# Kernel tuning notes

Hardware: AMD Instinct MI355X
Metric: run time of the kernel (lower is better)

## Reference

```python
import math
import jax, jax.numpy as jnp
from jax import lax

D_MODEL = 1024
BATCH = 32
SEQ = 2048
DEPTH = 1

CTX_LEN = 256
GRID_W = 64
S5_WIDTH = 512
S5_GROUP = 16
S5_GROUPS = S5_WIDTH // S5_GROUP
S5_STATE = 64
RW_WIDTH = D_MODEL - S5_WIDTH
RW_HEAD = 64
RW_HEADS = RW_WIDTH // RW_HEAD
RW_DECAY_LORA = 32
RW_AAA_LORA = 32
RW_GATE_LORA = 96
RW_COLS = 3 * RW_WIDTH + RW_DECAY_LORA + RW_AAA_LORA + RW_GATE_LORA
IN_COLS = S5_WIDTH + RW_COLS
PEER_HEADS = 8
PEER_NKEYS = 128
PEER_EXPERTS = PEER_NKEYS * PEER_NKEYS
PEER_QDIM = 256
PEER_HALF = PEER_QDIM // 2
PEER_TOPK = 16
PEER_BLOCK = 128
NORM_EPS = 1e-6
GN_EPS = 64e-5


F32 = jnp.float32


def rmsnorm(x, g):
    xf = x.astype(F32)
    y = xf * lax.rsqrt(jnp.mean(xf * xf, axis=-1, keepdims=True) + NORM_EPS)
    return y.astype(x.dtype) * g


def modulate(h, shift, scale):
    return h * (1 + scale) + shift


def s5_discretize(a_re, a_im, log_dt, b_re, b_im):
    a_re, a_im = a_re.astype(F32), a_im.astype(F32)
    b_re, b_im = b_re.astype(F32), b_im.astype(F32)
    dt = jnp.exp(log_dt.astype(F32))[:, None]
    mag = jnp.exp(dt * a_re)
    ab_re, ab_im = mag * jnp.cos(dt * a_im), mag * jnp.sin(dt * a_im)
    nr, ni = ab_re - 1.0, ab_im
    den = a_re * a_re + a_im * a_im
    cf_re = (nr * a_re + ni * a_im) / den
    cf_im = (ni * a_re - nr * a_im) / den
    bb_re = cf_re[..., None] * b_re - cf_im[..., None] * b_im
    bb_im = cf_re[..., None] * b_im + cf_im[..., None] * b_re
    return ab_re, ab_im, bb_re, bb_im


def _complex_affine_combine(e1, e2):
    a1r, a1i, b1r, b1i = e1
    a2r, a2i, b2r, b2i = e2
    return (a2r * a1r - a2i * a1i, a2r * a1i + a2i * a1r,
            a2r * b1r - a2i * b1i + b2r, a2r * b1i + a2i * b1r + b2i)


def s5_scan(u, disc, h0):
    ab_re, ab_im, bb_re, bb_im = disc
    bn, length, _ = u.shape
    uf = u.astype(F32).reshape(bn, length, S5_GROUPS, S5_GROUP)
    bu_re = jnp.einsum('blgh,gph->blgp', uf, bb_re)
    bu_im = jnp.einsum('blgh,gph->blgp', uf, bb_im)
    if h0 is not None:
        h0_re, h0_im = h0
        bu_re = bu_re.at[:, 0].add(ab_re * h0_re - ab_im * h0_im)
        bu_im = bu_im.at[:, 0].add(ab_re * h0_im + ab_im * h0_re)
    a_re = jnp.broadcast_to(ab_re, (1, length) + ab_re.shape)
    a_im = jnp.broadcast_to(ab_im, (1, length) + ab_im.shape)
    _, _, h_re, h_im = lax.associative_scan(_complex_affine_combine, (a_re, a_im, bu_re, bu_im), axis=1)
    return h_re, h_im


def s5_readout(h, c_re, c_im):
    h_re, h_im = h
    y = (jnp.einsum('blgp,ghp->blgh', h_re, c_re.astype(F32))
         - jnp.einsum('blgp,ghp->blgh', h_im, c_im.astype(F32)))
    return y.reshape(y.shape[0], y.shape[1], S5_WIDTH)


def s5_glu(y, w, b):
    y1 = jax.nn.gelu(y, approximate=False)
    return y1 * jax.nn.sigmoid(y1 @ w + b)


def s5_mixer(u_ctx, u_lat, p, need_ctx):
    y_lat = p['s5_d'] * u_lat
    y_ctx = p['s5_d'] * u_ctx if need_ctx else None
    for d in range(2):
        disc = s5_discretize(p['s5_a_re'][d], p['s5_a_im'][d], p['s5_log_dt'][d],
                             p['s5_b_re'][d], p['s5_b_im'][d])
        flip = (lambda t: jnp.flip(t, axis=1)) if d == 1 else (lambda t: t)
        hc = s5_scan(flip(u_ctx), disc, None)
        hl = s5_scan(flip(u_lat), disc, (hc[0][:, -1], hc[1][:, -1]))
        y_lat = y_lat + flip(s5_readout(hl, p['s5_c_re'][d], p['s5_c_im'][d]))
        if need_ctx:
            y_ctx = y_ctx + flip(s5_readout(hc, p['s5_c_re'][d], p['s5_c_im'][d]))
    out_lat = s5_glu(y_lat, p['s5_w_glu'], p['s5_b_glu']).astype(u_lat.dtype)
    out_ctx = s5_glu(y_ctx, p['s5_w_glu'], p['s5_b_glu']).astype(u_ctx.dtype) if need_ctx else None
    return out_lat, out_ctx


def shift_grid(z, rows):
    bn, length, ch = z.shape
    zg = z.reshape(bn, rows, GRID_W, ch)
    left = jnp.pad(zg[:, :, :-1], ((0, 0), (0, 0), (1, 0), (0, 0)))
    right = jnp.pad(zg[:, :, 1:], ((0, 0), (0, 0), (0, 1), (0, 0)))
    up = jnp.pad(zg[:, :-1], ((0, 0), (1, 0), (0, 0), (0, 0)))
    down = jnp.pad(zg[:, 1:], ((0, 0), (0, 1), (0, 0), (0, 0)))
    sel = jnp.arange(ch) % 4
    out = jnp.where(sel == 0, left, jnp.where(sel == 1, right, jnp.where(sel == 2, up, down)))
    return out.reshape(bn, length, ch)


def shift_seq(z):
    prev = jnp.pad(z[:, :-1], ((0, 0), (1, 0), (0, 0)))
    nxt = jnp.pad(z[:, 1:], ((0, 0), (0, 1), (0, 0)))
    return jnp.where(jnp.arange(z.shape[-1]) % 2 == 0, prev, nxt)


def _heads(t):
    return t.reshape(t.shape[0], t.shape[1], RW_HEADS, RW_HEAD).astype(F32)


def rwkv_streams(z, shifted, p):
    z = z + (shifted - z) * p['rw_mu']
    cuts = [RW_WIDTH, 2 * RW_WIDTH, 3 * RW_WIDTH, 3 * RW_WIDTH + RW_DECAY_LORA,
            3 * RW_WIDTH + RW_DECAY_LORA + RW_AAA_LORA]
    r, k, v, wl, al, gl = jnp.split(z, cuts, axis=-1)
    g = jax.nn.sigmoid(gl) @ p['rw_w_g2']
    kk = _heads(k * p['rw_k_k'])
    kk = kk * lax.rsqrt(jnp.sum(kk * kk, axis=-1, keepdims=True) + 1e-12)
    return {'r': _heads(r), 'k': k, 'v': _heads(v), 'wl': wl, 'al': al, 'g': g, 'kk': kk}


def rwkv_direction(st, p, d):
    w = -jax.nn.softplus(-(p['rw_w0'][d] + jnp.tanh(st['wl']) @ p['rw_w_w2'][d])) - 0.5
    decay = jnp.exp(-jnp.exp(w.astype(F32)))
    a = jax.nn.sigmoid(p['rw_a0'][d] + st['al'] @ p['rw_w_a2'][d])
    kd = _heads(st['k'] * (1 + (a - 1) * p['rw_k_a']))
    bonus = jnp.sum(st['r'] * kd * p['rw_r_k'].astype(F32), axis=-1, keepdims=True) * st['v']
    tm = lambda t: jnp.moveaxis(t, 1, 0)
    xs = (tm(st['r']), tm(_heads(decay)), tm(kd), tm(st['v']), tm(st['kk']), tm(_heads(a)))
    return xs, bonus


def rwkv_scan(xs, s0, reverse):
    def step(s, inp):
        r, w, k, v, kk, a = inp
        sa = jnp.einsum('bhvk,bhk->bhv', s, -kk)
        s = s * w[:, :, None, :] + sa[..., None] * (kk * a)[:, :, None, :] + v[..., None] * k[:, :, None, :]
        return s, jnp.einsum('bhvk,bhk->bhv', s, r)
    return lax.scan(step, s0, xs, reverse=reverse)


def rwkv_output(ys_f, ys_b, bonus, g, p, dtype):
    y = jnp.moveaxis(ys_f + ys_b, 0, 1)
    mu = jnp.mean(y, axis=-1, keepdims=True)
    var = jnp.mean(jnp.square(y - mu), axis=-1, keepdims=True)
    yn = ((y - mu) * lax.rsqrt(var + GN_EPS) * p['rw_ln_w'].reshape(RW_HEADS, RW_HEAD).astype(F32)
          + p['rw_ln_b'].reshape(RW_HEADS, RW_HEAD).astype(F32))
    out = (yn + bonus).reshape(y.shape[0], y.shape[1], RW_WIDTH) * g
    return out.astype(dtype)


def rwkv7_mixer(z_ctx, z_lat, rows, p, need_ctx):
    st_c = rwkv_streams(z_ctx, shift_seq(z_ctx), p)
    st_l = rwkv_streams(z_lat, shift_grid(z_lat, rows), p)
    s0 = jnp.zeros((z_lat.shape[0], RW_HEADS, RW_HEAD, RW_HEAD), F32)
    ys_l, ys_c, bon_l, bon_c = [], [], [], []
    for d in range(2):
        xs_c, b_c = rwkv_direction(st_c, p, d)
        xs_l, b_l = rwkv_direction(st_l, p, d)
        s_ctx, y_c = rwkv_scan(xs_c, s0, d == 1)
        _, y_l = rwkv_scan(xs_l, s_ctx, d == 1)
        ys_l.append(y_l); bon_l.append(b_l); ys_c.append(y_c); bon_c.append(b_c)
    out_lat = rwkv_output(ys_l[0], ys_l[1], bon_l[0] + bon_l[1], st_l['g'], p, z_lat.dtype)
    out_ctx = rwkv_output(ys_c[0], ys_c[1], bon_c[0] + bon_c[1], st_c['g'], p, z_ctx.dtype) if need_ctx else None
    return out_lat, out_ctx


def peer_ffn(h, p):
    bn, length, dm = h.shape
    w_q, keys, u_tab, v_tab = p['peer_w_q'], p['peer_keys'], p['peer_u'], p['peer_v']

    def block(hb):
        q = (hb @ w_q).reshape(PEER_BLOCK, PEER_HEADS, 2, PEER_HALF)
        s = jnp.einsum('thcd,hcnd->thcn', q, keys)
        s1, i1 = lax.top_k(s[:, :, 0], PEER_TOPK)
        s2, i2 = lax.top_k(s[:, :, 1], PEER_TOPK)
        cand_s = (s1[..., :, None] + s2[..., None, :]).reshape(PEER_BLOCK, PEER_HEADS, PEER_TOPK * PEER_TOPK)
        cand_i = (i1[..., :, None] * PEER_NKEYS + i2[..., None, :]).reshape(PEER_BLOCK, PEER_HEADS, PEER_TOPK * PEER_TOPK)
        best_s, pos = lax.top_k(cand_s, PEER_TOPK)
        idx = jnp.take_along_axis(cand_i, pos, axis=-1)
        gate = jax.nn.softmax(best_s.astype(F32), axis=-1)
        u = jnp.take(u_tab, idx, axis=0)
        act = jax.nn.gelu(jnp.einsum('td,thkd->thk', hb, u).astype(F32), approximate=False)
        v = jnp.take(v_tab, idx, axis=0)
        return jnp.einsum('thk,thkd->td', (gate * act).astype(hb.dtype), v)

    out = lax.map(block, h.reshape(-1, PEER_BLOCK, dm))
    return out.reshape(bn, length, dm).astype(h.dtype)


def hybrid_layer(h, hc, c, c_ctx, p, rows, update_ctx):
    mod = jax.nn.silu(c) @ p['w_ada'] + p['b_ada']
    mod_c = jax.nn.silu(c_ctx) @ p['w_ada'] + p['b_ada']
    sh1, sc1, g1, sh2, sc2, g2 = jnp.split(mod[:, None, :], 6, axis=-1)
    csh1, csc1, cg1, csh2, csc2, cg2 = jnp.split(mod_c, 6, axis=-1)

    hn = modulate(rmsnorm(h, p['norm1_g']), sh1, sc1)
    hcn = modulate(rmsnorm(hc, p['norm1_g']), csh1, csc1)
    proj = hn @ p['w_in']
    proj_c = hcn @ p['w_in']
    s5_l, s5_c = s5_mixer(proj_c[..., :S5_WIDTH], proj[..., :S5_WIDTH], p, update_ctx)
    rw_l, rw_c = rwkv7_mixer(proj_c[..., S5_WIDTH:], proj[..., S5_WIDTH:], rows, p, update_ctx)
    h = h + g1 * (jnp.concatenate([s5_l, rw_l], axis=-1) @ p['w_out'])
    h = h + g2 * peer_ffn(modulate(rmsnorm(h, p['norm2_g']), sh2, sc2), p)
    if update_ctx:
# ... rest of the reference not shown
```

## Files before the change

kernel.hip:

```cpp
#include <hip/hip_runtime.h>
#include <hip/hip_cooperative_groups.h>
#include <stdint.h>
#include <stdio.h>
namespace cg = cooperative_groups;

#ifndef MEGA
#define MEGA 1
#endif

typedef unsigned short u16;
using bf16x8 = __attribute__((ext_vector_type(8))) short;
using f32x4 = __attribute__((ext_vector_type(4))) float;
using u32x4 = __attribute__((ext_vector_type(4))) unsigned;

#define DM 1024
#define NLAT 65536
#define NCTX 8192
#define NTOK 73728
#define INC 2208
#define INCP 2304
#define NTHREADS 512
#define LDS_BYTES 131072

struct P {
  const float *x, *c, *ctx, *c_ctx, *w_ada, *b_ada, *norm1_g, *norm2_g, *w_in, *s5_a_re, *s5_a_im, *s5_log_dt,
      *s5_b_re, *s5_b_im, *s5_c_re, *s5_c_im, *s5_d, *s5_w_glu, *s5_b_glu, *rw_mu, *rw_w0, *rw_w_w2, *rw_a0, *rw_w_a2,
      *rw_w_g2, *rw_k_k, *rw_k_a, *rw_r_k, *rw_ln_w, *rw_ln_b, *w_out, *peer_w_q, *peer_keys, *peer_u, *peer_v, *norm_f_g;
  float* out;
  float* mod;
  u16 *win_t, *wout_t, *wq_t, *wglu_t, *wg2_t, *keys;
  unsigned char *utab, *vtab;
  float *usc, *vsc;
  float *s5ab, *s5bb;
  u16* s5ct;
  u16 *hn, *proj, *ys5f, *ys5b, *yrwf, *yrwb;
  float* bsc;
  u16* sg;
  int* idx;
  float* gate;
};

__device__ __forceinline__ u16 f2bf(float f) {
  unsigned u = __float_as_uint(f);
  u += 0x7fffu + ((u >> 16) & 1u);
  return (u16)(u >> 16);
}
__device__ __forceinline__ float bf2f(u16 h) { return __uint_as_float(((unsigned)h) << 16); }
__device__ __forceinline__ unsigned pack2(float a, float b) { return (unsigned)f2bf(a) | ((unsigned)f2bf(b) << 16); }
__device__ __forceinline__ float bflo(unsigned u) { return __uint_as_float(u << 16); }
__device__ __forceinline__ float bfhi(unsigned u) { return __uint_as_float(u & 0xffff0000u); }
__device__ __forceinline__ float wave_sum(float v) {
#pragma unroll
  for (int m = 32; m >= 1; m >>= 1) v += __shfl_xor(v, m, 64);
  return v;
}
__device__ __forceinline__ float gelu_exact(float x) { return 0.5f * x * (1.f + erff(x * 0.70710678118654752f)); }
__device__ __forceinline__ float sigmoidf(float x) { return 1.f / (1.f + __expf(-x)); }


typedef float v2f __attribute__((ext_vector_type(2)));
__device__ __forceinline__ float dpp_add(float v, const int ctrl, const int rmask) {
  int m;
  switch (ctrl) {
    case 0: m = __builtin_amdgcn_update_dpp(0, __float_as_int(v), 0xB1, 0xf, 0xf, true); break;
    case 1: m = __builtin_amdgcn_update_dpp(0, __float_as_int(v), 0x4E, 0xf, 0xf, true); break;
    case 2: m = __builtin_amdgcn_update_dpp(0, __float_as_int(v), 0x141, 0xf, 0xf, true); break;
    case 3: m = __builtin_amdgcn_update_dpp(0, __float_as_int(v), 0x140, 0xf, 0xf, true); break;
    case 4: m = __builtin_amdgcn_update_dpp(0, __float_as_int(v), 0x142, 0xa, 0xf, false); break;
    default: m = __builtin_amdgcn_update_dpp(0, __float_as_int(v), 0x143, 0xc, 0xf, false); break;
  }
  return v + __int_as_float(m);
}
__device__ __forceinline__ float wave_sum_u(float v) {
  v = dpp_add(v, 0, 0); v = dpp_add(v, 1, 0); v = dpp_add(v, 2, 0); v = dpp_add(v, 3, 0);
  v = dpp_add(v, 4, 0); v = dpp_add(v, 5, 0);
  return __int_as_float(__builtin_amdgcn_readlane(__float_as_int(v), 63));
}
__device__ __forceinline__ void convert_fp8_rows(const float* __restrict__ src, unsigned char* __restrict__ dst, float* __restrict__ sc,
                                                 int nrows, int bid, int nb) {
  const int wid = threadIdx.x >> 6, lane = threadIdx.x & 63;
  for (int row = bid * 8 + wid; row < nrows; row += nb * 8) {
    float4 v[4];
    float am = 0.f;
#pragma unroll
    for (int q = 0; q < 4; ++q) {
      v[q] = *(const float4*)(src + (size_t)row * 1024 + lane * 16 + q * 4);
      am = fmaxf(am, fmaxf(fmaxf(fabsf(v[q].x), fabsf(v[q].y)), fmaxf(fabsf(v[q].z), fabsf(v[q].w))));
    }
#pragma unroll
    for (int m = 32; m >= 1; m >>= 1) am = fmaxf(am, __shfl_xor(am, m, 64));
    float scl = am > 0.f ? 448.f / am : 1.f;
    unsigned o[4];
#pragma unroll
    for (int q = 0; q < 4; ++q) {
      int w = 0;
      w = __builtin_amdgcn_cvt_pk_fp8_f32(v[q].x * scl, v[q].y * scl, w, false);
      w = __builtin_amdgcn_cvt_pk_fp8_f32(v[q].z * scl, v[q].w * scl, w, true);
      o[q] = (unsigned)w;
    }
    *(uint4*)(dst + (size_t)row * 1024 + lane * 16) = make_uint4(o[0], o[1], o[2], o[3]);
    if (lane == 0) sc[row] = am > 0.f ? am / 448.f : 1.f;
  }
}

__device__ __forceinline__ void transpose_tiles(const float* __restrict__ src, int K, int N, u16* __restrict__ dst, int Kd, int Npad,
                                char* smem, int bid, int nb) {
  float* tile = (float*)smem;
  const int tid = threadIdx.x;
  const int nkt = Kd / 64, nnt = Npad / 64;
  for (int t = bid; t < nkt * nnt; t += nb) {
    int kt = t % nkt, nt = t / nkt;
    int k0 = kt * 64, n0 = nt * 64;
    __syncthreads();
#pragma unroll
    for (int it = 0; it < 8; ++it) {
      int i = (tid >> 6) + it * 8, j = tid & 63;
      int k = k0 + i, n = n0 + j;
      tile[i * 65 + j] = (k < K && n < N) ? src[(size_t)k * N + n] : 0.f;
    }
    __syncthreads();
    int n = tid >> 3, kc = (tid & 7) * 8;
    uint4 o;
    o.x = pack2(tile[(kc + 0) * 65 + n], tile[(kc + 1) * 65 + n]);
    o.y = pack2(tile[(kc + 2) * 65 + n], tile[(kc + 3) * 65 + n]);
    o.z = pack2(tile[(kc + 4) * 65 + n], tile[(kc + 5) * 65 + n]);
    o.w = pack2(tile[(kc + 6) * 65 + n], tile[(kc + 7) * 65 + n]);
    *(uint4*)(dst + (size_t)(n0 + n) * Kd + k0 + kc) = o;
  }
}

__device__ __forceinline__ void convert_bf16(const float* __restrict__ src, u16* __restrict__ dst, size_t n8, int bid, int nb) {
  for (size_t i = (size_t)bid * NTHREADS + threadIdx.x; i < n8; i += (size_t)nb * NTHREADS) {
    float4 a = *(const float4*)(src + i * 8), b = *(const float4*)(src + i * 8 + 4);
    uint4 o;
    o.x = pack2(a.x, a.y); o.y = pack2(a.z, a.w); o.z = pack2(b.x, b.y); o.w = pack2(b.z, b.w);
    *(uint4*)(dst + i * 8) = o;
  }
}

__device__ __forceinline__ void ph_prep(const P& p, char* smem, int bid, int nb) {
  const int tid = threadIdx.x;
  {
    float* sc = (float*)smem;
    float* red = (float*)(smem + 33 * 128 * 4);
    for (int item = bid; item < 96; item += nb) {
      const int j0 = item * 64, kg = tid >> 6, col = tid & 63;
      float acc[33];
#pragma unroll
      for (int b = 0; b < 33; ++b) acc[b] = 0.f;
      for (int ch = 0; ch < 8; ++ch) {
        __syncthreads();
        for (int e = tid; e < 33 * 128; e += NTHREADS) {
          int b = e >> 7, kk = e & 127;
          float cv = (b < 32) ? p.c[b * 1024 + ch * 128 + kk] : p.c_ctx[ch * 128 + kk];
          sc[e] = cv / (1.f + expf(-cv));
        }
        __syncthreads();
        for (int i = 0; i < 16; ++i) {
          int kk = kg * 16 + i;
          float w = p.w_ada[(size_t)(ch * 128 + kk) * 6144 + j0 + col];
#pragma unroll
          for (int b = 0; b < 33; ++b) acc[b] += sc[b * 128 + kk] * w;
        }
      }
#pragma unroll
      for (int b = 0; b < 33; ++b) red[(kg * 33 + b) * 64 + col] = acc[b];
      __syncthreads();
      for (int e = tid; e < 33 * 64; e += NTHREADS) {
        int b = e >> 6, cc = e & 63;
        float s = p.b_ada[j0 + cc];
#pragma unroll
        for (int k2 = 0; k2 < 8; ++k2) s += red[(k2 * 33 + b) * 64 + cc];
        p.mod[b * 6144 + j0 + cc] = s;
      }
      __syncthreads();
// ... 231 lines not shown
        for (int sub = 0; sub < 4; ++sub) {
#pragma unroll 4
          for (int i = 0; i < 16; ++i) {
            const float4* up = (const float4*)(U + (sub * 16 + i) * 16);
            float4 u0 = up[0], u1 = up[1], u2 = up[2], u3 = up[3];
            float ur[16] = {u0.x, u0.y, u0.z, u0.w, u1.x, u1.y, u1.z, u1.w, u2.x, u2.y, u2.z, u2.w, u3.x, u3.y, u3.z, u3.w};
            float br0 = 0.f, br1 = 0.f, bi0 = 0.f, bi1 = 0.f;
#pragma unroll
            for (int h = 0; h < 16; h += 2) {
              br0 += bbr[h] * ur[h]; br1 += bbr[h + 1] * ur[h + 1];
              bi0 += bbi[h] * ur[h]; bi1 += bbi[h + 1] * ur[h + 1];
            }
            float nr = abr * hr - abi * hi + (br0 + br1);
            float ni = abr * hi + abi * hr + (bi0 + bi1);
            hr = nr; hi = ni;
            if (seg) H[i * 68 + lane] = pack2(hr, hi);
          }
          if (seg) {
            f32x4 acc = (f32x4){0.f, 0.f, 0.f, 0.f};
#pragma unroll
            for (int kb = 0; kb < 4; ++kb) {
              bf16x8 a = *(const bf16x8*)((const u16*)H + fr * 136 + kb * 32 + fq * 8);
              acc = __builtin_amdgcn_mfma_f32_16x16x32_bf16(a, cf[kb], acc, 0, 0, 0);
            }
#pragma unroll
            for (int j = 0; j < 4; ++j) {
              int pi = sub * 16 + fq * 4 + j;
              int pos = c0 + pi;
              int t = d ? (L - 1 - pos) : pos;
              float y = acc[j];
              if (d == 0) y += dcoef * U[pi * 16 + fr];
              ydst[(size_t)(b * 2048 + t) * 512 + g * 16 + fr] = f2bf(y);
            }
          }
        }
      }
    }
  }
}

__device__ __forceinline__ float4 mix_load4(const u16* __restrict__ proj, size_t row, int col, const size_t* nrow,
                                            const bool* nval, float4 mu) {
  uint2 cz = *(const uint2*)(proj + row * INC + col);
  float z[4] = {bflo(cz.x), bfhi(cz.x), bflo(cz.y), bfhi(cz.y)};
  float o[4];
  float m[4] = {mu.x, mu.y, mu.z, mu.w};
#pragma unroll
  for (int j = 0; j < 4; ++j) {
    float nbv = 0.f;
    if (nval[j]) {
      u16 t = proj[nrow[j] * INC + col + j];
      nbv = bf2f(t);
    }
    o[j] = z[j] + (nbv - z[j]) * m[j];
  }
  return make_float4(o[0], o[1], o[2], o[3]);
}
__device__ __forceinline__ void neighbours(bool isctx, size_t row, int t, size_t* nrow, bool* nval) {
  if (isctx) {
    nrow[0] = row - 1; nval[0] = t > 0;
    nrow[1] = row + 1; nval[1] = t < 255;
    nrow[2] = row - 1; nval[2] = t > 0;
    nrow[3] = row + 1; nval[3] = t < 255;
  } else {
    int col = t & 63, gr = t >> 6;
    nrow[0] = row - 1; nval[0] = col > 0;
    nrow[1] = row + 1; nval[1] = col < 63;
    nrow[2] = row - 64; nval[2] = gr > 0;
    nrow[3] = row + 64; nval[3] = gr < 31;
  }
}

__device__ __forceinline__ void ph_rwscan(const P& p, char* smem, int bid, int nb) {
  const int tid = threadIdx.x, sl = tid >> 8, stid = tid & 255, wv = stid >> 6, lane = tid & 63;
  char* sb = smem + sl * 49152;
  float* OPS = (float*)sb;
  float* LW = (float*)(sb + 24576);
  float* LA = LW + 512;
  float* WW = (float*)(sb + 28672);
  float* WA = WW + 2048;
  float* YB = (float*)(sb + 45056);
  const int tt = stid >> 4, part = stid & 15;
  const int vrow = wv * 16 + (lane >> 2), kq = lane & 3;
  for (int sp = bid; sp < 256; sp += nb) {
    const int s = sp * 2 + sl;
    const int d = s & 1, h = (s >> 1) & 7, b = s >> 4;
    __syncthreads();
    for (int e = stid; e < 2048; e += 256) {
      int j = e >> 6, cc = e & 63;
      WW[e] = p.rw_w_w2[(size_t)(d * 32 + j) * 512 + h * 64 + cc];
      WA[e] = p.rw_w_a2[(size_t)(d * 32 + j) * 512 + h * 64 + cc];
    }
    const int hc = h * 64 + part * 4;
    const float4 w0v = *(const float4*)(p.rw_w0 + d * 512 + hc);
    const float4 a0v = *(const float4*)(p.rw_a0 + d * 512 + hc);
    const float4 kkv = *(const float4*)(p.rw_k_k + hc);
    const float4 kav = *(const float4*)(p.rw_k_a + hc);
    const float4 rkv = *(const float4*)(p.rw_r_k + hc);
    const float4 mur = *(const float4*)(p.rw_mu + hc);
    const float4 muk = *(const float4*)(p.rw_mu + 512 + hc);
    const float4 muv = *(const float4*)(p.rw_mu + 1024 + hc);
    const float4 mul = *(const float4*)(p.rw_mu + 1536 + part * 4);
    u16* ydst = d ? p.yrwb : p.yrwf;
    float S[16];
#pragma unroll
    for (int i = 0; i < 16; ++i) S[i] = 0.f;
    for (int seg = 0; seg < 2; ++seg) {
      const int L = seg ? 2048 : 256;
      const size_t rowbase = seg ? (size_t)b * 2048 : (size_t)NLAT + b * 256;
      for (int c0 = 0; c0 < L; c0 += 16) {
        const int pos = c0 + tt;
        const int t = d ? (L - 1 - pos) : pos;
        const size_t row = rowbase + t;
        size_t nrow[4];
        bool nval[4];
        neighbours(seg == 0, row, t, nrow, nval);
        float4 r4 = mix_load4(p.proj, row, 512 + hc, nrow, nval, mur);
        float4 k4 = mix_load4(p.proj, row, 512 + 512 + hc, nrow, nval, muk);
        float4 v4 = mix_load4(p.proj, row, 512 + 1024 + hc, nrow, nval, muv);
        float4 l4 = mix_load4(p.proj, row, 512 + 1536 + part * 4, nrow, nval, mul);
        if (part < 8) {
          *(float4*)(LW + tt * 32 + part * 4) = make_float4(tanhf(l4.x), tanhf(l4.y), tanhf(l4.z), tanhf(l4.w));
        } else {
          *(float4*)(LA + tt * 32 + (part - 8) * 4) = l4;
        }
        __syncthreads();
        float wp[4] = {w0v.x, w0v.y, w0v.z, w0v.w};
        float ap[4] = {a0v.x, a0v.y, a0v.z, a0v.w};
#pragma unroll 8
        for (int j = 0; j < 32; ++j) {
          float lw = LW[tt * 32 + j], la = LA[tt * 32 + j];
          float4 ww = *(const float4*)(WW + j * 64 + part * 4);
          float4 wa = *(const float4*)(WA + j * 64 + part * 4);
          wp[0] += lw * ww.x; wp[1] += lw * ww.y; wp[2] += lw * ww.z; wp[3] += lw * ww.w;
          ap[0] += la * wa.x; ap[1] += la * wa.y; ap[2] += la * wa.z; ap[3] += la * wa.w;
        }
        float rr[4] = {r4.x, r4.y, r4.z, r4.w}, kk4[4] = {k4.x, k4.y, k4.z, k4.w};
        float kkc[4] = {kkv.x, kkv.y, kkv.z, kkv.w}, kac[4] = {kav.x, kav.y, kav.z, kav.w}, rkc[4] = {rkv.x, rkv.y, rkv.z, rkv.w};
        float dec[4], aa[4], kd[4], kkr[4];
        float ss = 0.f, bon = 0.f;
#pragma unroll
        for (int i = 0; i < 4; ++i) {
          float xw = -wp[i];
          float sp_ = fmaxf(xw, 0.f) + log1pf(expf(-fabsf(xw)));
          float wl = -sp_ - 0.5f;
          dec[i] = expf(-expf(wl));
          aa[i] = 1.f / (1.f + expf(-ap[i]));
          kd[i] = kk4[i] * (1.f + (aa[i] - 1.f) * kac[i]);
          kkr[i] = kk4[i] * kkc[i];
          ss += kkr[i] * kkr[i];
          bon += rr[i] * kd[i] * rkc[i];
        }
#pragma unroll
        for (int m = 1; m < 16; m <<= 1) {
          ss += __shfl_xor(ss, m, 64);
          bon += __shfl_xor(bon, m, 64);
        }
        float inv = rsqrtf(ss + 1e-12f);
        float* o = OPS + tt * 384 + part * 4;
        *(float4*)(o + 0) = r4;
        *(float4*)(o + 64) = make_float4(dec[0], dec[1], dec[2], dec[3]);
        *(float4*)(o + 128) = make_float4(kd[0], kd[1], kd[2], kd[3]);
        *(float4*)(o + 192) = make_float4(-kkr[0] * inv, -kkr[1] * inv, -kkr[2] * inv, -kkr[3] * inv);
        *(float4*)(o + 256) = make_float4(kkr[0] * inv * aa[0], kkr[1] * inv * aa[1], kkr[2] * inv * aa[2], kkr[3] * inv * aa[3]);
        *(float4*)(o + 320) = v4;
        if (seg && part == 0) p.bsc[((size_t)d * NLAT + row) * 8 + h] = bon;
        __syncthreads();
        for (int i = 0; i < 16; ++i) {
          const float* oo = OPS + i * 384 + kq * 16;
          float kn[16], wv_[16], bv[16], kdv[16];
#pragma unroll
          for (int q = 0; q < 4; ++q) {
            float4 a = *(const float4*)(oo + 192 + q * 4);
            kn[q * 4] = a.x; kn[q * 4 + 1] = a.y; kn[q * 4 + 2] = a.z; kn[q * 4 + 3] = a.w;
            float4 w_ = *(const float4*)(oo + 64 + q * 4);
            wv_[q * 4] = w_.x; wv_[q * 4 + 1] = w_.y; wv_[q * 4 + 2] = w_.z; wv_[q * 4 + 3] = w_.w;
            float4 b_ = *(const float4*)(oo + 256 + q * 4);
            bv[q * 4] = b_.x; bv[q * 4 + 1] = b_.y; bv[q * 4 + 2] = b_.z; bv[q * 4 + 3] = b_.w;
            float4 k_ = *(const float4*)(oo + 128 + q * 4);
            kdv[q * 4] = k_.x; kdv[q * 4 + 1] = k_.y; kdv[q * 4 + 2] = k_.z; kdv[q * 4 + 3] = k_.w;
          }
          float vv = OPS[i * 384 + 320 + vrow];
          float s0 = 0.f, s1 = 0.f, s2 = 0.f, s3 = 0.f;
#pragma unroll
          for (int q = 0; q < 16; q += 4) {
            s0 += S[q] * kn[q]; s1 += S[q + 1] * kn[q + 1]; s2 += S[q + 2] * kn[q + 2]; s3 += S[q + 3] * kn[q + 3];
          }
          float sa = (s0 + s1) + (s2 + s3);
          sa += __shfl_xor(sa, 1, 64);
          sa += __shfl_xor(sa, 2, 64);
#pragma unroll
          for (int q = 0; q < 16; ++q) S[q] = S[q] * wv_[q] + sa * bv[q] + vv * kdv[q];
          if (seg) {
            float rv[16];
#pragma unroll
            for (int q = 0; q < 4; ++q) {
              float4 a = *(const float4*)(oo + q * 4);
              rv[q * 4] = a.x; rv[q * 4 + 1] = a.y; rv[q * 4 + 2] = a.z; rv[q * 4 + 3] = a.w;
            }
            float y0 = 0.f, y1 = 0.f, y2 = 0.f, y3 = 0.f;
#pragma unroll
            for (int q = 0; q < 16; q += 4) {
              y0 += S[q] * rv[q]; y1 += S[q + 1] * rv[q + 1]; y2 += S[q + 2] * rv[q + 2]; y3 += S[q + 3] * rv[q + 3];
            }
            float y = (y0 + y1) + (y2 + y3);
            y += __shfl_xor(y, 1, 64);
            y += __shfl_xor(y, 2, 64);
            if (kq == 0) YB[i * 64 + vrow] = y;
          }
        }
        __syncthreads();
        if (seg) {
          float4 yv = *(const float4*)(YB + tt * 64 + part * 4);
          uint2 o2;
          o2.x = pack2(yv.x, yv.y); o2.y = pack2(yv.z, yv.w);
          *(uint2*)(ydst + row * 512 + hc) = o2;
        }
      }
    }
  }
}

__device__ __forceinline__ void ph_mixprep(const P& p, int bid, int nb) {
  const int wid = threadIdx.x >> 6, lane = threadIdx.x & 63;
  const int c8 = lane * 8;
  for (int row = bid * 8 + wid; row < NLAT; row += nb * 8) {
    const int t = row & 2047;
    {
      uint4 a = *(const uint4*)(p.ys5f + (size_t)row * 512 + c8), b2 = *(const uint4*)(p.ys5b + (size_t)row * 512 + c8);
      unsigned au[4] = {a.x, a.y, a.z, a.w}, bu[4] = {b2.x, b2.y, b2.z, b2.w}, ou[4];
#pragma unroll
      for (int q = 0; q < 4; ++q) {
        float y0 = bflo(au[q]) + bflo(bu[q]), y1 = bfhi(au[q]) + bfhi(bu[q]);
        ou[q] = pack2(gelu_exact(y0), gelu_exact(y1));
      }
      *(uint4*)(p.ys5f + (size_t)row * 512 + c8) = make_uint4(ou[0], ou[1], ou[2], ou[3]);
    }
    float y[8];
    {
      uint4 a = *(const uint4*)(p.yrwf + (size_t)row * 512 + c8), b2 = *(const uint4*)(p.yrwb + (size_t)row * 512 + c8);
      unsigned au[4] = {a.x, a.y, a.z, a.w}, bu[4] = {b2.x, b2.y, b2.z, b2.w};
#pragma unroll
      for (int q = 0; q < 4; ++q) {
        y[2 * q] = bflo(au[q]) + bflo(bu[q]);
        y[2 * q + 1] = bfhi(au[q]) + bfhi(bu[q]);
      }
    }
    float sm = 0.f;
#pragma unroll
    for (int i = 0; i < 8; ++i) sm += y[i];
    sm += __shfl_xor(sm, 1, 64); sm += __shfl_xor(sm, 2, 64); sm += __shfl_xor(sm, 4, 64);
    float mu = sm * (1.f / 64.f);
    float sv = 0.f;
#pragma unroll
    for (int i = 0; i < 8; ++i) sv += (y[i] - mu) * (y[i] - mu);
    sv += __shfl_xor(sv, 1, 64); sv += __shfl_xor(sv, 2, 64); sv += __shfl_xor(sv, 4, 64);
    float rs = rsqrtf(sv * (1.f / 64.f) + 64e-5f);
    size_t nrow[4];
    bool nval[4];
    neighbours(false, (size_t)row, t, nrow, nval);
    float v[8];
    {
      int col = 512 + 1024 + c8;
      uint4 cz = *(const uint4*)(p.proj + (size_t)row * INC + col);
      unsigned cu[4] = {cz.x, cz.y, cz.z, cz.w};
      float4 m0 = *(const float4*)(p.rw_mu + 1024 + c8), m1 = *(const float4*)(p.rw_mu + 1024 + c8 + 4);
      float mm[8] = {m0.x, m0.y, m0.z, m0.w, m1.x, m1.y, m1.z, m1.w};
#pragma unroll
      for (int i = 0; i < 8; ++i) {
        float z = (i & 1) ? bfhi(cu[i >> 1]) : bflo(cu[i >> 1]);
        float nbv = 0.f;
        if (nval[i & 3]) nbv = bf2f(p.proj[nrow[i & 3] * INC + col + i]);
        v[i] = z + (nbv - z) * mm[i];
      }
    }
    const int head = lane >> 3;
    float bs = p.bsc[(size_t)row * 8 + head] + p.bsc[((size_t)NLAT + row) * 8 + head];
    {
      float4 w0 = *(const float4*)(p.rw_ln_w + c8), w1 = *(const float4*)(p.rw_ln_w + c8 + 4);
      float4 b0 = *(const float4*)(p.rw_ln_b + c8), b1 = *(const float4*)(p.rw_ln_b + c8 + 4);
      float lw[8] = {w0.x, w0.y, w0.z, w0.w, w1.x, w1.y, w1.z, w1.w};
      float lb[8] = {b0.x, b0.y, b0.z, b0.w, b1.x, b1.y, b1.z, b1.w};
      float o[8];
#pragma unroll
      for (int i = 0; i < 8; ++i) o[i] = (y[i] - mu) * rs * lw[i] + lb[i] + bs * v[i];
      *(uint4*)(p.yrwf + (size_t)row * 512 + c8) = make_uint4(pack2(o[0], o[1]), pack2(o[2], o[3]), pack2(o[4], o[5]), pack2(o[6], o[7]));
    }
    if (lane < 16) {
      unsigned ou[4] = {0u, 0u, 0u, 0u};
      if (lane < 12) {
        int col = 512 + 1600 + c8;
        uint4 cz = *(const uint4*)(p.proj + (size_t)row * INC + col);
        unsigned cu[4] = {cz.x, cz.y, cz.z, cz.w};
        float4 m0 = *(const float4*)(p.rw_mu + 1600 + c8), m1 = *(const float4*)(p.rw_mu + 1600 + c8 + 4);
        float mm[8] = {m0.x, m0.y, m0.z, m0.w, m1.x, m1.y, m1.z, m1.w};
        float gsig[8];
#pragma unroll
        for (int i = 0; i < 8; ++i) {
          float z = (i & 1) ? bfhi(cu[i >> 1]) : bflo(cu[i >> 1]);
          float nbv = 0.f;
          if (nval[i & 3]) nbv = bf2f(p.proj[nrow[i & 3] * INC + col + i]);
          float zm = z + (nbv - z) * mm[i];
          gsig[i] = 1.f / (1.f + expf(-zm));
        }
#pragma unroll
        for (int q = 0; q < 4; ++q) ou[q] = pack2(gsig[2 * q], gsig[2 * q + 1]);
      }
      *(uint4*)(p.sg + (size_t)row * 128 + c8) = make_uint4(ou[0], ou[1], ou[2], ou[3]);
    }
  }
}

__constant__ unsigned char CAND_I[52] = {0,0,0,0,0,0,0,0,0,0,0,0,0,0,0,0, 1,1,1,1,1,1,1,1, 2,2,2,2,2, 3,3,3,3, 4,4,4, 5,5, 6,6, 7,7, 8,9,10,11,12,13,14,15, 0,0};
__constant__ unsigned char CAND_J[52] = {0,1,2,3,4,5,6,7,8,9,10,11,12,13,14,15, 0,1,2,3,4,5,6,7, 0,1,2,3,4, 0,1,2,3, 0,1,2, 0,1, 0,1, 0,1, 0,0,0,0,0,0,0,0, 0,0};

#define SC_LD 132
__device__ __forceinline__ void ph_route(const P& p, char* smem, int bid, int nb) {
  float* SC = (float*)smem;
  float* TS = (float*)(smem + 2 * 64 * SC_LD * 4);
  int* TI = (int*)(TS + 2 * 64 * 16);
  const u16* Q = p.proj;
  const int tid = threadIdx.x, wid = tid >> 6, lane = tid & 63, fr = lane & 15, fq = lane >> 4;
  for (int item = bid; item < 1024 * 8; item += nb) {
    const int h = item & 7, row0 = (item >> 3) * 64;
    {
      const int c = wid >> 2, mrow = (wid & 3) * 16;
      f32x4 acc[8];
#pragma unroll
      for (int ni = 0; ni < 8; ++ni) acc[ni] = (f32x4){0.f, 0.f, 0.f, 0.f};
#pragma unroll
      for (int ks = 0; ks < 4; ++ks) {
        bf16x8 a = *(const bf16x8*)(Q + (size_t)(row0 + mrow + fr) * 2048 + h * 256 + c * 128 + ks * 32 + fq * 8);
#pragma unroll
        for (int ni = 0; ni < 8; ++ni) {
          bf16x8 bfr = *(const bf16x8*)(p.keys + ((size_t)(h * 2 + c) * 128 + ni * 16 + fr) * 128 + ks * 32 + fq * 8);
          acc[ni] = __builtin_amdgcn_mfma_f32_16x16x32_bf16(a, bfr, acc[ni], 0, 0, 0);
        }
      }
#pragma unroll
      for (int ni = 0; ni < 8; ++ni)
#pragma unroll
        for (int j = 0; j < 4; ++j) SC[(c * 64 + mrow + fq * 4 + j) * SC_LD + ni * 16 + fr] = acc[ni][j];
    }
    __syncthreads();
    {
      const int task = tid >> 2, q4 = tid & 3;
      const int c = task >> 6, t = task & 63;
      float val[32];
#pragma unroll
      for (int i = 0; i < 32; ++i) val[i] = SC[(c * 64 + t) * SC_LD + i * 4 + q4];
      for (int r = 0; r < 16; ++r) {
        float m = val[0];
#pragma unroll
        for (int i = 1; i < 32; ++i) m = fmaxf(m, val[i]);
        int li = 31;
#pragma unroll
        for (int i = 30; i >= 0; --i) li = (val[i] == m) ? i : li;
        int n = li * 4 + q4;
#pragma unroll
        for (int sh = 1; sh <= 2; sh <<= 1) {
          float om = __shfl_xor(m, sh, 64);
          int on = __shfl_xor(n, sh, 64);
          bool take = (om > m) || (om == m && on < n);
          m = take ? om : m;
          n = take ? on : n;
        }
        const int wi = n >> 2;
        const bool mine = (n & 3) == q4;
#pragma unroll
        for (int i = 0; i < 32; ++i) val[i] = (mine && i == wi) ? -INFINITY : val[i];
        if (q4 == (r & 3)) {
          TS[(c * 64 + t) * 16 + r] = m;
          TI[(c * 64 + t) * 16 + r] = n;
        }
      }
    }
    __syncthreads();
    if (tid < 256) {
      const int t = tid >> 2, q4 = tid & 3;
      float val[13];
      int cid[13];
#pragma unroll
      for (int e = 0; e < 13; ++e) {
        int ci = q4 + 4 * e;
        if (ci < 50) {
          int i = CAND_I[ci], j = CAND_J[ci];
          val[e] = TS[t * 16 + i] + TS[(64 + t) * 16 + j];
          cid[e] = i * 16 + j;
        } else { val[e] = -INFINITY; cid[e] = 1 << 20; }
      }
      float bs_[16];
      int bi_[16];
#pragma unroll
      for (int r = 0; r < 16; ++r) {
        float m = val[0]; int f = cid[0]; int le = 0;
#pragma unroll
        for (int e = 1; e < 13; ++e) {
          bool take = (val[e] > m) || (val[e] == m && cid[e] < f);
          m = take ? val[e] : m; f = take ? cid[e] : f; le = take ? e : le;
        }
        float wm = m; int wf = f;
#pragma unroll
        for (int sh = 1; sh <= 2; sh <<= 1) {
          float om = __shfl_xor(wm, sh, 64);
          int of = __shfl_xor(wf, sh, 64);
          bool take = (om > wm) || (om == wm && of < wf);
          wm = take ? om : wm; wf = take ? of : wf;
        }
        const bool mine = (wf == f) && (wm == m);
#pragma unroll
        for (int e = 0; e < 13; ++e) val[e] = (mine && e == le) ? -INFINITY : val[e];
        bs_[r] = wm; bi_[r] = wf;
      }
      float den = 0.f, ex[16];
#pragma unroll
      for (int r = 0; r < 16; ++r) { ex[r] = __expf(bs_[r] - bs_[0]); den += ex[r]; }
      float rden = 1.f / den;
      const size_t obase = ((size_t)(row0 + t) * 8 + h) * 16;
#pragma unroll
      for (int r = 0; r < 16; ++r) {
        if ((r & 3) == q4) {
          int i = bi_[r] >> 4, j = bi_[r] & 15;
          p.idx[obase + r] = TI[t * 16 + i] * 128 + TI[(64 + t) * 16 + j];
          p.gate[obase + r] = ex[r] * rden;
        }
      }
    }
    __syncthreads();
  }
}

__device__ __forceinline__ void ph_ffn(const P& p, float* __restrict__ dst, int bid, int nb) {
  const int wid = threadIdx.x >> 6, lane = threadIdx.x & 63;
  const u16* H2N = p.hn;
  for (int row = bid * 8 + wid; row < NLAT; row += nb * 8) {
    float hx[16];
    {
      uint4 a = *(const uint4*)(H2N + (size_t)row * 1024 + lane * 16), b2 = *(const uint4*)(H2N + (size_t)row * 1024 + lane * 16 + 8);
      unsigned au[8] = {a.x, a.y, a.z, a.w, b2.x, b2.y, b2.z, b2.w};
#pragma unroll
      for (int q = 0; q < 8; ++q) { hx[2 * q] = bflo(au[q]); hx[2 * q + 1] = bfhi(au[q]); }
    }
    const int id0 = p.idx[(size_t)row * 128 + lane], id1 = p.idx[(size_t)row * 128 + 64 + lane];
    const float us0 = p.usc[id0], us1 = p.usc[id1];
    const float gv0 = p.gate[(size_t)row * 128 + lane] * p.vsc[id0], gv1 = p.gate[(size_t)row * 128 + 64 + lane] * p.vsc[id1];
    float oacc[16];
#pragma unroll
    for (int i = 0; i < 16; ++i) oacc[i] = 0.f;
#pragma unroll
    for (int hf = 0; hf < 2; ++hf) {
      const int idv = hf ? id1 : id0;
      const float usv = hf ? us1 : us0, gvv = hf ? gv1 : gv0;
#pragma unroll 1
      for (int e0 = 0; e0 < 64; e0 += 8) {
        uint4 ur[8], vr[8];
        float usq[8], gvq[8];
#pragma unroll
        for (int q = 0; q < 8; ++q) {
          const int id = __builtin_amdgcn_readlane(idv, e0 + q);
          usq[q] = __int_as_float(__builtin_amdgcn_readlane(__float_as_int(usv), e0 + q));
          gvq[q] = __int_as_float(__builtin_amdgcn_readlane(__float_as_int(gvv), e0 + q));
          ur[q] = *(const uint4*)(p.utab + (size_t)id * 1024 + lane * 16);
          vr[q] = *(const uint4*)(p.vtab + (size_t)id * 1024 + lane * 16);
        }
#pragma unroll
        for (int q = 0; q < 8; ++q) {
          const unsigned uu[4] = {ur[q].x, ur[q].y, ur[q].z, ur[q].w};
          float s0 = 0.f, s1 = 0.f;
#pragma unroll
          for (int k = 0; k < 4; ++k) {
            v2f lo = __builtin_amdgcn_cvt_pk_f32_fp8((int)uu[k], false), hi = __builtin_amdgcn_cvt_pk_f32_fp8((int)uu[k], true);
            s0 += hx[4 * k] * lo[0]; s1 += hx[4 * k + 1] * lo[1];
            s0 += hx[4 * k + 2] * hi[0]; s1 += hx[4 * k + 3] * hi[1];
          }
          const float dot = wave_sum_u(s0 + s1) * usq[q];
          const float cf = gvq[q] * gelu_exact(dot);
          const unsigned vv[4] = {vr[q].x, vr[q].y, vr[q].z, vr[q].w};
#pragma unroll
          for (int k = 0; k < 4; ++k) {
            v2f lo = __builtin_amdgcn_cvt_pk_f32_fp8((int)vv[k], false), hi = __builtin_amdgcn_cvt_pk_f32_fp8((int)vv[k], true);
            oacc[4 * k] += cf * lo[0]; oacc[4 * k + 1] += cf * lo[1];
            oacc[4 * k + 2] += cf * hi[0]; oacc[4 * k + 3] += cf * hi[1];
          }
        }
      }
    }
    const int b = row >> 11;
    float h3[16];
    float ss = 0.f;
#pragma unroll
    for (int q = 0; q < 4; ++q) {
      const int col = lane * 16 + q * 4;
      float4 a0 = *(const float4*)(p.out + (size_t)row * 1024 + col);
      float4 q0 = *(const float4*)(p.mod + b * 6144 + 5 * 1024 + col);
      h3[q * 4 + 0] = a0.x + q0.x * oacc[q * 4 + 0];
      h3[q * 4 + 1] = a0.y + q0.y * oacc[q * 4 + 1];
      h3[q * 4 + 2] = a0.z + q0.z * oacc[q * 4 + 2];
      h3[q * 4 + 3] = a0.w + q0.w * oacc[q * 4 + 3];
      ss += h3[q * 4] * h3[q * 4] + h3[q * 4 + 1] * h3[q * 4 + 1] + h3[q * 4 + 2] * h3[q * 4 + 2] + h3[q * 4 + 3] * h3[q * 4 + 3];
    }
    ss = wave_sum_u(ss);
    const float rstd = rsqrtf(ss * (1.f / 1024.f) + 1e-6f);
#pragma unroll
    for (int q = 0; q < 4; ++q) {
      const int col = lane * 16 + q * 4;
      float4 n0 = *(const float4*)(p.norm_f_g + col);
      *(float4*)(dst + (size_t)row * 1024 + col) =
          make_float4(h3[q * 4] * rstd * n0.x, h3[q * 4 + 1] * rstd * n0.y, h3[q * 4 + 2] * rstd * n0.z, h3[q * 4 + 3] * rstd * n0.w);
    }
  }
}

#define NPHASES 11
template <int PH>
__device__ __forceinline__ void run_phase(const P& p, char* smem, int bid, int nb, bool rep = false) {
  if (PH == 0) ph_prep(p, smem, bid, nb);
  if (PH == 1) ph_norm(p, 0, bid, nb);
  if (PH == 2) gemm_phase(p.hn, 1024, p.win_t, 1024, 1024, NTOK, INCP, smem, bid, nb, EpiProj{p.proj});
  if (PH == 3) { ph_s5scan(p, smem, bid, nb); ph_rwscan(p, smem, bid, nb); }
  if (PH == 4) ph_mixprep(p, bid, nb);
  if (PH == 5) {
    gemm_phase(p.ys5f, 512, p.wglu_t, 512, 512, NLAT, 512, smem, bid, nb, EpiGlu{p.ys5f, p.s5_b_glu, p.hn});
    gemm_phase(p.sg, 128, p.wg2_t, 128, 128, NLAT, 512, smem, bid, nb, EpiGate{p.yrwf, p.hn});
  }
  if (PH == 6) gemm_phase(p.hn, 1024, p.wout_t, 1024, 1024, NLAT, 1024, smem, bid, nb, EpiWout{p.x, p.mod, p.out});
  if (PH == 7) ph_norm(p, 1, bid, nb);
  if (PH == 8) gemm_phase(p.hn, 1024, p.wq_t, 1024, 1024, NLAT, 2048, smem, bid, nb, EpiQ{p.proj});
  if (PH == 9) ph_route(p, smem, bid, nb);
  if (PH == 10) ph_ffn(p, rep ? (float*)p.proj : p.out, bid, nb);
  if (PH == 11) ph_s5scan(p, smem, bid, nb);
  if (PH == 12) ph_rwscan(p, smem, bid, nb);
}
#ifndef REPMASK
#define REPMASK 0
#endif
#define REP(n) ((REPMASK >> (n)) & 1)
#define PHASE(n) if (ph_lo <= n && n < ph_hi) { if (n > ph_lo) grid.sync(); if (REP(n)) { run_phase<n>(p, smem, bid, nb, true); __syncthreads(); } if (n == 3 && REP(11)) { run_phase<11>(p, smem, bid, nb); __syncthreads(); } if (n == 3 && REP(12)) { run_phase<12>(p, smem, bid, nb); __syncthreads(); } run_phase<n>(p, smem, bid, nb); }
__global__ void __launch_bounds__(NTHREADS) mega(P p, int ph_lo, int ph_hi) {
  extern __shared__ __attribute__((aligned(16))) char smem[];
  cg::grid_group grid = cg::this_grid();
  const int bid = blockIdx.x, nb = gridDim.x;
  PHASE(0) PHASE(1) PHASE(2) PHASE(3) PHASE(4) PHASE(5) PHASE(6) PHASE(7) PHASE(8) PHASE(9) PHASE(10)
}

extern "C" void kernel_launch(void* const* d_in, const int* in_sizes, int n_in, void* d_out, int out_size, void* d_ws,
                              size_t ws_size, hipStream_t stream) {
  static int grid_blocks = 0;
  if (!grid_blocks) {
    int dev = 0, cus = 0, per_cu = 0;
    hipGetDevice(&dev);
    hipDeviceGetAttribute(&cus, hipDeviceAttributeMultiprocessorCount, dev);
    hipFuncSetAttribute((const void*)mega, hipFuncAttributeMaxDynamicSharedMemorySize, LDS_BYTES);
    hipOccupancyMaxActiveBlocksPerMultiprocessor(&per_cu, (const void*)mega, NTHREADS, LDS_BYTES);
    if (per_cu < 1) { fprintf(stderr, "occupancy query returned %d\n", per_cu); per_cu = 1; }
    grid_blocks = cus;
  }
  P p{};
  const float** fp = (const float**)&p;
  for (int i = 0; i < 36; ++i) fp[i] = (const float*)d_in[i];
  p.out = (float*)d_out;
  char* w = (char*)d_ws;
  size_t off = 0;
  auto take = [&](size_t bytes) { char* r = w + off; off += (bytes + 255) & ~(size_t)255; return r; };
  p.mod = (float*)take(33 * 6144 * 4);
  p.win_t = (u16*)take((size_t)INCP * 1024 * 2);
  p.wout_t = (u16*)take((size_t)1024 * 1024 * 2);
  p.wq_t = (u16*)take((size_t)2048 * 1024 * 2);
  p.wglu_t = (u16*)take((size_t)512 * 512 * 2);
  p.wg2_t = (u16*)take((size_t)512 * 128 * 2);
  p.keys = (u16*)take((size_t)8 * 2 * 128 * 128 * 2);
  p.utab = (unsigned char*)take((size_t)16384 * 1024);
  p.vtab = (unsigned char*)take((size_t)16384 * 1024);
  p.usc = (float*)take(16384 * 4);
  p.vsc = (float*)take(16384 * 4);
  p.s5ab = (float*)take(4096 * 2 * 4);
  p.s5bb = (float*)take(4096 * 32 * 4);
  p.s5ct = (u16*)take(2 * 32 * 16 * 128 * 2);
  p.hn = (u16*)take((size_t)NTOK * 1024 * 2);
// ... 22 lines not shown
```

Before: 9.505 ms.

## Use packed monotone keys for PEER top-k, stage keys in LDS, DPP reductions

PEER routing now packs each score into a monotone unsigned key with the column index in the low bits. Each top-k step becomes a plain integer max plus a DPP quad max, replacing float max, index search and shuffle tie-breaking, and the selected entry is cleared directly in LDS. Product keys for the current head are staged in LDS once per head change instead of re-read from global per MFMA. Several quad-wide shuffle reductions in the RWKV scan and routing become DPP adds. Truncating the low mantissa bits can alter tie order and near-tie selections, and the larger LDS footprint may reduce occupancy.

```diff
diff --git a/kernel.hip b/kernel.hip
--- a/kernel.hip
+++ b/kernel.hip
@@ -20,7 +20,7 @@
 #define INC 2208
 #define INCP 2304
 #define NTHREADS 512
-#define LDS_BYTES 131072
+#define LDS_BYTES 163840
 
 struct P {
   const float *x, *c, *ctx, *c_ctx, *w_ada, *b_ada, *norm1_g, *norm2_g, *w_in, *s5_a_re, *s5_a_im, *s5_log_dt,
@@ -558,9 +558,9 @@
           bon += rr[i] * kd[i] * rkc[i];
         }
 #pragma unroll
-        for (int m = 1; m < 16; m <<= 1) {
-          ss += __shfl_xor(ss, m, 64);
-          bon += __shfl_xor(bon, m, 64);
+        for (int m = 0; m < 4; ++m) {
+          ss = dpp_add(ss, m, 0);
+          bon = dpp_add(bon, m, 0);
         }
         float inv = rsqrtf(ss + 1e-12f);
         float* o = OPS + tt * 384 + part * 4;
@@ -593,8 +593,8 @@
             s0 += S[q] * kn[q]; s1 += S[q + 1] * kn[q + 1]; s2 += S[q + 2] * kn[q + 2]; s3 += S[q + 3] * kn[q + 3];
           }
           float sa = (s0 + s1) + (s2 + s3);
-          sa += __shfl_xor(sa, 1, 64);
-          sa += __shfl_xor(sa, 2, 64);
+          sa = dpp_add(sa, 0, 0);
+          sa = dpp_add(sa, 1, 0);
 #pragma unroll
           for (int q = 0; q < 16; ++q) S[q] = S[q] * wv_[q] + sa * bv[q] + vv * kdv[q];
           if (seg) {
@@ -610,8 +610,8 @@
               y0 += S[q] * rv[q]; y1 += S[q + 1] * rv[q + 1]; y2 += S[q + 2] * rv[q + 2]; y3 += S[q + 3] * rv[q + 3];
             }
             float y = (y0 + y1) + (y2 + y3);
-            y += __shfl_xor(y, 1, 64);
-            y += __shfl_xor(y, 2, 64);
+            y = dpp_add(y, 0, 0);
+            y = dpp_add(y, 1, 0);
             if (kq == 0) YB[i * 64 + vrow] = y;
           }
         }
@@ -720,116 +720,143 @@
 __constant__ unsigned char CAND_I[52] = {0,0,0,0,0,0,0,0,0,0,0,0,0,0,0,0, 1,1,1,1,1,1,1,1, 2,2,2,2,2, 3,3,3,3, 4,4,4, 5,5, 6,6, 7,7, 8,9,10,11,12,13,14,15, 0,0};
 __constant__ unsigned char CAND_J[52] = {0,1,2,3,4,5,6,7,8,9,10,11,12,13,14,15, 0,1,2,3,4,5,6,7, 0,1,2,3,4, 0,1,2,3, 0,1,2, 0,1, 0,1, 0,1, 0,0,0,0,0,0,0,0, 0,0};
 
-#define SC_LD 132
+#define SC_LD 144
+#define KL_LD 136
+__device__ __forceinline__ unsigned umax_quad(unsigned v) {
+  unsigned o = (unsigned)__builtin_amdgcn_update_dpp(0, (int)v, 0xB1, 0xf, 0xf, true);
+  v = v > o ? v : o;
+  o = (unsigned)__builtin_amdgcn_update_dpp(0, (int)v, 0x4E, 0xf, 0xf, true);
+  return v > o ? v : o;
+}
+__device__ __forceinline__ unsigned mono_key(float f) {
+  unsigned u = __float_as_uint(f);
+  return u ^ ((u >> 31) ? 0xFFFFFFFFu : 0x80000000u);
+}
+__device__ __forceinline__ float mono_inv(unsigned k) {
+  unsigned u = (k >> 31) ? (k ^ 0x80000000u) : ~k;
+  return __uint_as_float(u);
+}
+__device__ __forceinline__ unsigned umax3(unsigned a, unsigned b, unsigned c) {
+  unsigned m = a > b ? a : b;
+  return m > c ? m : c;
+}
 __device__ __forceinline__ void ph_route(const P& p, char* smem, int bid, int nb) {
-  float* SC = (float*)smem;
-  float* TS = (float*)(smem + 2 * 64 * SC_LD * 4);
+  u16* KL = (u16*)smem;
+  unsigned* SC = (unsigned*)(smem + 2 * 128 * KL_LD * 2);
+  float* TS = (float*)(SC + 2 * 64 * SC_LD);
   int* TI = (int*)(TS + 2 * 64 * 16);
   const u16* Q = p.proj;
   const int tid = threadIdx.x, wid = tid >> 6, lane = tid & 63, fr = lane & 15, fq = lane >> 4;
+  int cur_h = -1;
   for (int item = bid; item < 1024 * 8; item += nb) {
     const int h = item & 7, row0 = (item >> 3) * 64;
+    if (h != cur_h) {
+      __syncthreads();
+      for (int e = tid; e < 2 * 128 * 16; e += NTHREADS) {
+        int r = e >> 4, kc = (e & 15) * 8;
+        *(uint4*)(KL + r * KL_LD + kc) = *(const uint4*)(p.keys + ((size_t)h * 256 + r) * 128 + kc);
+      }
+      cur_h = h;
+      __syncthreads();
+    }
     {
       const int c = wid >> 2, mrow = (wid & 3) * 16;
       f32x4 acc[8];
 #pragma unroll
       for (int ni = 0; ni < 8; ++ni) acc[ni] = (f32x4){0.f, 0.f, 0.f, 0.f};
+      bf16x8 a[4];
+#pragma unroll
+      for (int ks = 0; ks < 4; ++ks)
+        a[ks] = *(const bf16x8*)(Q + (size_t)(row0 + mrow + fr) * 2048 + h * 256 + c * 128 + ks * 32 + fq * 8);
 #pragma unroll
       for (int ks = 0; ks < 4; ++ks) {
-        bf16x8 a = *(const bf16x8*)(Q + (size_t)(row0 + mrow + fr) * 2048 + h * 256 + c * 128 + ks * 32 + fq * 8);
 #pragma unroll
         for (int ni = 0; ni < 8; ++ni) {
-          bf16x8 bfr = *(const bf16x8*)(p.keys + ((size_t)(h * 2 + c) * 128 + ni * 16 + fr) * 128 + ks * 32 + fq * 8);
-          acc[ni] = __builtin_amdgcn_mfma_f32_16x16x32_bf16(a, bfr, acc[ni], 0, 0, 0);
+          bf16x8 bfr = *(const bf16x8*)(KL + (c * 128 + ni * 16 + fr) * KL_LD + ks * 32 + fq * 8);
+          acc[ni] = __builtin_amdgcn_mfma_f32_16x16x32_bf16(a[ks], bfr, acc[ni], 0, 0, 0);
         }
       }
 #pragma unroll
       for (int ni = 0; ni < 8; ++ni)
 #pragma unroll
-        for (int j = 0; j < 4; ++j) SC[(c * 64 + mrow + fq * 4 + j) * SC_LD + ni * 16 + fr] = acc[ni][j];
+        for (int j = 0; j < 4; ++j) {
+          const int n = ni * 16 + fr;
+          SC[(c * 64 + mrow + fq * 4 + j) * SC_LD + n] = (mono_key(acc[ni][j]) & ~127u) | (unsigned)(127 - n);
+        }
     }
     __syncthreads();
     {
       const int task = tid >> 2, q4 = tid & 3;
-      const int c = task >> 6, t = task & 63;
-      float val[32];
-#pragma unroll
-      for (int i = 0; i < 32; ++i) val[i] = SC[(c * 64 + t) * SC_LD + i * 4 + q4];
+      unsigned* rowp = SC + task * SC_LD;
       for (int r = 0; r < 16; ++r) {
-        float m = val[0];
-#pragma unroll
-        for (int i = 1; i < 32; ++i) m = fmaxf(m, val[i]);
-        int li = 31;
-#pragma unroll
-        for (int i = 30; i >= 0; --i) li = (val[i] == m) ? i : li;
-        int n = li * 4 + q4;
-#pragma unroll
-        for (int sh = 1; sh <= 2; sh <<= 1) {
-          float om = __shfl_xor(m, sh, 64);
-          int on = __shfl_xor(n, sh, 64);
-          bool take = (om > m) || (om == m && on < n);
-          m = take ? om : m;
-          n = take ? on : n;
-        }
-        const int wi = n >> 2;
-        const bool mine = (n & 3) == q4;
-#pragma unroll
-        for (int i = 0; i < 32; ++i) val[i] = (mine && i == wi) ? -INFINITY : val[i];
+        unsigned m = 0;
+#pragma unroll
+        for (int j = 0; j < 8; ++j) {
+          uint4 v = *(const uint4*)(rowp + 16 * j + 4 * q4);
+          m = umax3(m, v.x, v.y);
+          m = umax3(m, v.z, v.w);
+        }
+        m = umax_quad(m);
+        const int n = 127 - (int)(m & 127u);
+        if (((n >> 2) & 3) == q4) rowp[n] = 0u;
         if (q4 == (r & 3)) {
-          TS[(c * 64 + t) * 16 + r] = m;
-          TI[(c * 64 + t) * 16 + r] = n;
+          TS[task * 16 + r] = mono_inv(m & ~127u);
+          TI[task * 16 + r] = n;
         }
       }
     }
     __syncthreads();
     if (tid < 256) {
       const int t = tid >> 2, q4 = tid & 3;
-      float val[13];
-      int cid[13];
+      unsigned val[13];
 #pragma unroll
       for (int e = 0; e < 13; ++e) {
-        int ci = q4 + 4 * e;
-        if (ci < 50) {
-          int i = CAND_I[ci], j = CAND_J[ci];
-          val[e] = TS[t * 16 + i] + TS[(64 + t) * 16 + j];
-          cid[e] = i * 16 + j;
-        } else { val[e] = -INFINITY; cid[e] = 1 << 20; }
-      }
-      float bs_[16];
-      int bi_[16];
+        const int ci = q4 + 4 * e;
+        const int i = CAND_I[ci], j = CAND_J[ci];
+        const float sv = TS[t * 16 + i] + TS[(64 + t) * 16 + j];
+        val[e] = (ci < 50) ? ((mono_key(sv) & ~255u) | (unsigned)(255 - (i * 16 + j))) : 0u;
+      }
+      unsigned mine[4] = {0u, 0u, 0u, 0u};
+      unsigned first = 0u;
 #pragma unroll
       for (int r = 0; r < 16; ++r) {
-        float m = val[0]; int f = cid[0]; int le = 0;
-#pragma unroll
-        for (int e = 1; e < 13; ++e) {
-          bool take = (val[e] > m) || (val[e] == m && cid[e] < f);
-          m = take ? val[e] : m; f = take ? cid[e] : f; le = take ? e : le;
-        }
-        float wm = m; int wf = f;
-#pragma unroll
-        for (int sh = 1; sh <= 2; sh <<= 1) {
-          float om = __shfl_xor(wm, sh, 64);
-          int of = __shfl_xor(wf, sh, 64);
-          bool take = (om > wm) || (om == wm && of < wf);
-          wm = take ? om : wm; wf = take ? of : wf;
-        }
-        const bool mine = (wf == f) && (wm == m);
-#pragma unroll
-        for (int e = 0; e < 13; ++e) val[e] = (mine && e == le) ? -INFINITY : val[e];
-        bs_[r] = wm; bi_[r] = wf;
-      }
-      float den = 0.f, ex[16];
-#pragma unroll
-      for (int r = 0; r < 16; ++r) { ex[r] = __expf(bs_[r] - bs_[0]); den += ex[r]; }
-      float rden = 1.f / den;
+        unsigned m = umax3(val[0], val[1], val[2]);
+        m = umax3(m, val[3], val[4]);
+        m = umax3(m, val[5], val[6]);
+        m = umax3(m, val[7], val[8]);
+        m = umax3(m, val[9], val[10]);
+        m = umax3(m, val[11], val[12]);
+        m = umax_quad(m);
+#pragma unroll
+        for (int e = 0; e < 13; ++e) val[e] = (val[e] == m) ? 0u : val[e];
+        if (r == 0) first = m;
+        mine[r >> 2] = (q4 == (r & 3)) ? m : mine[r >> 2];
+      }
+      float smax;
+      {
+        const int cid = 255 - (int)(first & 255u);
+        smax = TS[t * 16 + (cid >> 4)] + TS[(64 + t) * 16 + (cid & 15)];
+      }
+      float ex[4];
+      int eid[4];
+      float part = 0.f;
+#pragma unroll
+      for (int k = 0; k < 4; ++k) {
+        const int cid = 255 - (int)(mine[k] & 255u);
+        const int i = cid >> 4, j = cid & 15;
+        const float sv = TS[t * 16 + i] + TS[(64 + t) * 16 + j];
+        ex[k] = __expf(sv - smax);
+        part += ex[k];
+        eid[k] = TI[t * 16 + i] * 128 + TI[(64 + t) * 16 + j];
+      }
+      part = dpp_add(part, 0, 0);
+      part = dpp_add(part, 1, 0);
+      const float rden = 1.f / part;
       const size_t obase = ((size_t)(row0 + t) * 8 + h) * 16;
 #pragma unroll
-      for (int r = 0; r < 16; ++r) {
-        if ((r & 3) == q4) {
-          int i = bi_[r] >> 4, j = bi_[r] & 15;
-          p.idx[obase + r] = TI[t * 16 + i] * 128 + TI[(64 + t) * 16 + j];
-          p.gate[obase + r] = ex[r] * rden;
-        }
+      for (int k = 0; k < 4; ++k) {
+        p.idx[obase + 4 * k + q4] = eid[k];
+        p.gate[obase + 4 * k + q4] = ex[k] * rden;
       }
     }
     __syncthreads();
```

Measured after the change: 8.317 ms. 1.14x faster.
